# Optimization experiments

Hardware: AMD Instinct MI355X
Metric: run time of the kernel (lower is better)

Reference implementation:

```python
"""Two-layer hybrid decoder trunk (Hymba-style parallel head groups).

Each layer:
  h = RMSNorm(x)
  u = h @ W_in  (single combined projection, columns split among head groups)
    short gated conv group : B, C, X  -> B * causal_depthwise_conv3(C * X)
    sliding-window GQA group: q, k, v  -> rotary, window-128 banded attention with per-head sinks
  x = x + W_out( concat[ RMSNorm(conv_out), RMSNorm(attn_out) ] )
  x = x + CrossAttn( RMSNorm(x), RMSNorm(mem) )     (4 heads over 256 memory tokens)
  x = x + W_down( relu(RMSNorm(x) @ W_up) ** 2 )
final RMSNorm.

Inputs: x (BATCH, SEQ, D_MODEL) f32, mem (BATCH, 256, D_MODEL) f32,
        positions (BATCH, SEQ) int32, per-layer params stacked on a leading DEPTH axis.
Output: (BATCH, SEQ, D_MODEL).
"""
import math
import jax, jax.numpy as jnp
from jax import lax
import numpy as np

D_MODEL = 1024
BATCH = 4
SEQ = 4096
DEPTH = 2

N_MEM = 256
CONV_WIDTH_CH = D_MODEL // 2
CONV_K = 3
HEAD_DIM = 64
N_Q_HEADS = (D_MODEL // 2) // HEAD_DIM
N_KV_HEADS = 2
GROUP = N_Q_HEADS // N_KV_HEADS
ATTN_WIDTH = N_Q_HEADS * HEAD_DIM
KV_WIDTH = N_KV_HEADS * HEAD_DIM
WINDOW = 128
BLOCK = WINDOW
ROPE_THETA = 10000.0
N_X_HEADS = 4
X_HEAD_DIM = D_MODEL // N_X_HEADS
D_FF = 4 * D_MODEL
EPS = 1e-6
IN_COLS = 3 * CONV_WIDTH_CH + ATTN_WIDTH + 2 * KV_WIDTH


def rmsnorm(x, g):
    xf = x.astype(jnp.float32)
    y = xf * lax.rsqrt(jnp.mean(xf * xf, axis=-1, keepdims=True) + EPS)
    return (y * g.astype(jnp.float32)).astype(x.dtype)


def rotary_tables(positions, dtype):
    inv_freq = ROPE_THETA ** (-jnp.arange(0, HEAD_DIM, 2, dtype=jnp.float32) / HEAD_DIM)
    ang = positions.astype(jnp.float32)[..., None] * inv_freq
    return jnp.cos(ang)[:, :, None, :].astype(dtype), jnp.sin(ang)[:, :, None, :].astype(dtype)


def apply_rotary(t, cos, sin):
    t1, t2 = jnp.split(t, 2, axis=-1)
    return jnp.concatenate([t1 * cos - t2 * sin, t2 * cos + t1 * sin], axis=-1)


def causal_short_conv(u, w):
    s = u.shape[1]
    up = jnp.pad(u, ((0, 0), (CONV_K - 1, 0), (0, 0)))
    return sum(w[k] * up[:, k:k + s] for k in range(CONV_K))


def sliding_window_attention(q, k, v, sinks):
    b, s = q.shape[0], q.shape[1]
    nb = s // BLOCK
    qb = q.reshape(b, nb, BLOCK, N_KV_HEADS, GROUP, HEAD_DIM)
    kb = k.reshape(b, nb, BLOCK, N_KV_HEADS, HEAD_DIM)
    vb = v.reshape(b, nb, BLOCK, N_KV_HEADS, HEAD_DIM)

    def with_prev(t):
        prev = jnp.pad(t[:, :-1], ((0, 0), (1, 0), (0, 0), (0, 0), (0, 0)))
        return jnp.concatenate([prev, t], axis=2)

    kw, vw = with_prev(kb), with_prev(vb)
    scale = 1.0 / math.sqrt(HEAD_DIM)
    sc = jnp.einsum('bnqhgd,bnkhd->bnhgqk', qb, kw).astype(jnp.float32) * scale
    qi = jnp.arange(BLOCK)[:, None]
    ki = jnp.arange(2 * BLOCK)[None, :]
    diff = BLOCK + qi - ki
    band = (diff >= 0) & (diff < WINDOW)
    blk = jnp.arange(nb)[:, None, None]
    mask = band[None] & ((blk > 0) | (ki >= BLOCK)[None])
    sc = jnp.where(mask[None, :, None, None], sc, -jnp.inf)
    sink = sinks.astype(jnp.float32).reshape(N_KV_HEADS, GROUP)[None, None, :, :, None, None]
    m = jnp.maximum(jnp.max(sc, axis=-1, keepdims=True), sink)
    p = jnp.exp(sc - m)
    denom = jnp.sum(p, axis=-1, keepdims=True) + jnp.exp(sink - m)
    p = (p / denom).astype(v.dtype)
    o = jnp.einsum('bnhgqk,bnkhd->bnqhgd', p, vw)
    return o.reshape(b, s, ATTN_WIDTH)


def memory_cross_attention(h, memn, wq, wkv, wo):
    b, s, _ = h.shape
    q = (h @ wq).reshape(b, s, N_X_HEADS, X_HEAD_DIM)
    kv = memn @ wkv
    k, v = jnp.split(kv, 2, axis=-1)
    k = k.reshape(b, -1, N_X_HEADS, X_HEAD_DIM)
    v = v.reshape(b, -1, N_X_HEADS, X_HEAD_DIM)
    sc = jnp.einsum('bshd,bmhd->bhsm', q, k).astype(jnp.float32) / math.sqrt(X_HEAD_DIM)
    p = jax.nn.softmax(sc, axis=-1).astype(v.dtype)
    o = jnp.einsum('bhsm,bmhd->bshd', p, v).reshape(b, s, D_MODEL)
    return o @ wo


def setup_inputs(seed: int = 0) -> dict:
    key = jax.random.key(seed)
    ks = jax.random.split(key, 20)
    f32 = jnp.float32

    def nrm(k, shape, scale):
        return jax.random.normal(k, shape, f32) * scale

    def gain(k, shape):
        return 1.0 + 0.02 * jax.random.normal(k, shape, f32)

    return {
        "x": jax.random.normal(ks[0], (BATCH, SEQ, D_MODEL), f32),
        "mem": jax.random.normal(ks[1], (BATCH, N_MEM, D_MODEL), f32),
        "positions": jnp.broadcast_to(jnp.arange(SEQ, dtype=jnp.int32), (BATCH, SEQ)),
        "norm_mix_g": gain(ks[2], (DEPTH, D_MODEL)),
        "w_in": nrm(ks[3], (DEPTH, D_MODEL, IN_COLS), D_MODEL ** -0.5),
        "conv_w": nrm(ks[4], (DEPTH, CONV_K, CONV_WIDTH_CH), CONV_K ** -0.5),
        "sinks": nrm(ks[5], (DEPTH, N_Q_HEADS), 0.5),
        "gnorm_conv_g": gain(ks[6], (DEPTH, CONV_WIDTH_CH)),
        "gnorm_attn_g": gain(ks[7], (DEPTH, ATTN_WIDTH)),
        "w_out": nrm(ks[8], (DEPTH, CONV_WIDTH_CH + ATTN_WIDTH, D_MODEL), (CONV_WIDTH_CH + ATTN_WIDTH) ** -0.5),
        "norm_x_g": gain(ks[9], (DEPTH, D_MODEL)),
        "norm_mem_g": gain(ks[10], (DEPTH, D_MODEL)),
        "wx_q": nrm(ks[11], (DEPTH, D_MODEL, D_MODEL), D_MODEL ** -0.5),
        "wx_kv": nrm(ks[12], (DEPTH, D_MODEL, 2 * D_MODEL), D_MODEL ** -0.5),
        "wx_o": nrm(ks[13], (DEPTH, D_MODEL, D_MODEL), D_MODEL ** -0.5),
        "norm_mlp_g": gain(ks[14], (DEPTH, D_MODEL)),
        "w_up": nrm(ks[15], (DEPTH, D_MODEL, D_FF), D_MODEL ** -0.5),
        "w_down": nrm(ks[16], (DEPTH, D_FF, D_MODEL), D_FF ** -0.5),
        "final_g": gain(ks[17], (D_MODEL,)),
    }


def reference(x, mem, positions, norm_mix_g, w_in, conv_w, sinks, gnorm_conv_g,
              gnorm_attn_g, w_out, norm_x_g, norm_mem_g, wx_q, wx_kv, wx_o,
              norm_mlp_g, w_up, w_down, final_g):
    b, s, _ = x.shape
    cos, sin = rotary_tables(positions, x.dtype)
    splits = np.cumsum([CONV_WIDTH_CH, CONV_WIDTH_CH, CONV_WIDTH_CH, ATTN_WIDTH, KV_WIDTH]).tolist()
    for l in range(DEPTH):
        h = rmsnorm(x, norm_mix_g[l])
        u = h @ w_in[l]
        gb, gc, xc, q, k, v = jnp.split(u, splits, axis=-1)
        conv_out = gb * causal_short_conv(gc * xc, conv_w[l])
        q = apply_rotary(q.reshape(b, s, N_Q_HEADS, HEAD_DIM), cos, sin)
        k = apply_rotary(k.reshape(b, s, N_KV_HEADS, HEAD_DIM), cos, sin)
        v = v.reshape(b, s, N_KV_HEADS, HEAD_DIM)
        attn_out = sliding_window_attention(q, k, v, sinks[l])
        mixed = jnp.concatenate([rmsnorm(conv_out, gnorm_conv_g[l]),
                                 rmsnorm(attn_out, gnorm_attn_g[l])], axis=-1)
        x = x + mixed @ w_out[l]
        x = x + memory_cross_attention(rmsnorm(x, norm_x_g[l]), rmsnorm(mem, norm_mem_g[l]),
                                       wx_q[l], wx_kv[l], wx_o[l])
        hm = rmsnorm(x, norm_mlp_g[l])
        x = x + jnp.square(jax.nn.relu(hm @ w_up[l])) @ w_down[l]
    return rmsnorm(x, final_g)
```

## Files before the change

### kernel.hip

```cpp
#include <hip/hip_runtime.h>
#include <hip/hip_cooperative_groups.h>
#include <cstdio>
#include <cstdint>
namespace cg = cooperative_groups;

#ifndef REP0
#define REP0 1
#endif
#ifndef REP1
#define REP1 1
#endif
#ifndef REP2
#define REP2 1
#endif
#ifndef REP4
#define REP4 1
#endif
#ifndef REP5
#define REP5 1
#endif
#ifndef REP7
#define REP7 1
#endif
#ifndef FORCE_FALLBACK
// ... 259 lines not shown
        for (int ai = 0; ai < 2; ++ai)
#pragma unroll
            for (int m = 0; m < 4; ++m) {
                const int rl = ai * HALF + wr * 64 + m * 16 + fr;
                const f32x2 a = X[rl * 4 + 0], b = X[rl * 4 + 1], c = X[rl * 4 + 2], d = X[rl * 4 + 3];
                const float M = fmaxf(fmaxf(a.x, b.x), fmaxf(c.x, d.x));
                const float tot = a.y * __builtin_amdgcn_exp2f(a.x - M) + b.y * __builtin_amdgcn_exp2f(b.x - M) + c.y * __builtin_amdgcn_exp2f(c.x - M) + d.y * __builtin_amdgcn_exp2f(d.x - M);
                const float sc = __builtin_amdgcn_exp2f(mw[ai][m] - M) / tot;
                bf16_t* rowp = P + (size_t)(row0 + ai * HALF + m * 16) * ldc + col0;
#pragma unroll
                for (int bj = 0; bj < 2; ++bj) {
                    const f32x4 v0 = acc[ai][bj][m][0] * sc, v1 = acc[ai][bj][m][1] * sc;
                    u32x4 w; w.x = pk2(v0[0], v0[1]); w.y = pk2(v0[2], v0[3]); w.z = pk2(v1[0], v1[1]); w.w = pk2(v1[2], v1[3]);
                    *(u32x4*)(rowp + bj * HALF) = w;
                }
            }
        asm volatile("s_waitcnt lgkmcnt(0)" ::: "memory"); __builtin_amdgcn_s_barrier(); asm volatile("" ::: "memory");
    }
};

template <class Epi>
DI void gemm_phase(LAS unsigned char* lds, LAS unsigned char* scr, const Gemm g, const StaticOrder& S, const Epi& E) {
    int tid = threadIdx.x; asm volatile("" : "+v"(tid));
    const int wid = __builtin_amdgcn_readfirstlane(tid >> 6), lane = tid & 63, wr = wid >> 2, wc = wid & 3, fr = lane & 15, fq = lane >> 4;
    const int nt = g.K / BK;
    unsigned voffA[2], voffB[2];
#pragma unroll
    for (int i = 0; i < 2; ++i) { int R, C; stage_rc(tid * 16 + i * 8192, R, C); const int Rb = Epi::PERM ? ((R & ~31) + perm32(R & 31)) : R;
        voffA[i] = (unsigned)(R * g.lda + C) * 2u; voffB[i] = (unsigned)(Rb * g.ldb + C) * 2u; }
    const size_t kstep = (size_t)(BK * 2);
    const size_t hsA = (size_t)HALF * g.lda * 2, hsB = (size_t)HALF * g.ldb * 2;
    const unsigned ldsw = (unsigned)wid * 1024u;
    const int aoff = lds_byte(wr * 64 + fr, fq * 8), boff = lds_byte(wc * 32 + fr, fq * 8);
#define PG8_SA(b, h) (((b) * 2 + (h)) * HTB)
#define PG8_SB(b, h) ((4 + (b) * 2 + (h)) * HTB)
#define PG8_STAGE(bufoff, gbase, voff) do { _Pragma("unroll") for (int _i = 0; _i < 2; ++_i) \
        __builtin_amdgcn_global_load_lds((const unsigned*)((const char*)(gbase) + (voff)[_i]), (LAS unsigned*)(lds + (bufoff) + ldsw + _i * 8192), 16, 0, 0); } while (0)
#define PG8_LDA(dst, b, h) do { _Pragma("unroll") for (int m = 0; m < 4; ++m) _Pragma("unroll") for (int k = 0; k < 2; ++k) dst[m][k] = *(const LAS bf16x8*)(lds + PG8_SA(b, h) + aoff + m * 2048 + k * 1024); } while (0)
#define PG8_LDB(dst, b, h) do { _Pragma("unroll") for (int n = 0; n < 2; ++n) _Pragma("unroll") for (int k = 0; k < 2; ++k) dst[n][k] = *(const LAS bf16x8*)(lds + PG8_SB(b, h) + boff + n * 2048 + k * 1024); } while (0)
#define PG8_MMA(ai, bj, At, Bt) do { __builtin_amdgcn_s_setprio(1); _Pragma("unroll") for (int m = 0; m < 4; ++m) _Pragma("unroll") for (int n = 0; n < 2; ++n) _Pragma("unroll") for (int k = 0; k < 2; ++k) \
        acc[ai][bj][m][n] = __builtin_amdgcn_mfma_f32_16x16x32_bf16(Bt[n][k], At[m][k], acc[ai][bj][m][n], 0, 0, 0); __builtin_amdgcn_s_setprio(0); } while (0)
#define PG8_WAIT_V(n) asm volatile("s_waitcnt vmcnt(" #n ")" ::: "memory")
#define PG8_WAIT_L(n) asm volatile("s_waitcnt lgkmcnt(" #n ")" ::: "memory")
#define PG8_BAR __builtin_amdgcn_s_barrier()
#define PG8_SCHED __builtin_amdgcn_sched_barrier(0)
    Unit cur, nxt; int ui = 0;
    if (!S.next(0, cur)) return;
    Acc acc;
#pragma unroll
    for (int a = 0; a < 2; ++a)
#pragma unroll
        for (int b = 0; b < 2; ++b)
#pragma unroll
            for (int m = 0; m < 4; ++m)
#pragma unroll
                for (int n = 0; n < 2; ++n) acc[a][b][m][n] = (f32x4){0.f, 0.f, 0.f, 0.f};
    bf16x8 At[4][2], B0[2][2], B1[2][2];
    const char* cA = abase(g, cur); const char* cB = bbase(g, cur);
    PG8_STAGE(PG8_SB(0, 0), cB, voffB); PG8_STAGE(PG8_SB(0, 1), cB + hsB, voffB); PG8_STAGE(PG8_SA(0, 0), cA, voffA); PG8_STAGE(PG8_SA(0, 1), cA + hsA, voffA);
    if (wr == 1) PG8_BAR;
    PG8_WAIT_V(2); PG8_BAR;
    PG8_STAGE(PG8_SB(1, 0), cB + kstep, voffB); PG8_STAGE(PG8_SA(1, 0), cA + kstep, voffA); PG8_STAGE(PG8_SB(1, 1), cB + hsB + kstep, voffB);
    PG8_WAIT_V(6); PG8_BAR;
    for (;;) {
        const bool has_next = S.next(ui + 1, nxt);
        const char* nA = has_next ? abase(g, nxt) : cA; const char* nB = has_next ? bbase(g, nxt) : cB;
        for (int t = 0; t < nt; t += 2) {
            const bool last = (t == nt - 2);
            const char* a1 = cA + (size_t)(t + 1) * kstep;
            const char* a2 = last ? nA : cA + (size_t)(t + 2) * kstep; const char* b2 = last ? nB : cB + (size_t)(t + 2) * kstep;
            const char* a3 = a2 + kstep; const char* b3 = b2 + kstep;
            PG8_LDB(B0, 0, 0); PG8_LDB(B1, 0, 1); PG8_SCHED; PG8_LDA(At, 0, 0); PG8_STAGE(PG8_SA(1, 1), a1 + hsA, voffA);
            PG8_WAIT_V(8); PG8_WAIT_L(0); PG8_BAR; PG8_MMA(0, 0, At, B0); PG8_MMA(0, 1, At, B1); PG8_BAR; PG8_SCHED;
            PG8_LDA(At, 0, 1); PG8_STAGE(PG8_SB(0, 0), b2, voffB); PG8_STAGE(PG8_SB(0, 1), b2 + hsB, voffB); PG8_STAGE(PG8_SA(0, 0), a2, voffA);
            PG8_WAIT_V(8); PG8_WAIT_L(0); PG8_BAR; PG8_MMA(1, 0, At, B0); PG8_MMA(1, 1, At, B1); PG8_BAR; PG8_SCHED;
            PG8_LDB(B0, 1, 0); PG8_LDB(B1, 1, 1); PG8_SCHED; PG8_LDA(At, 1, 0); PG8_STAGE(PG8_SA(0, 1), a2 + hsA, voffA);
            PG8_WAIT_V(8); PG8_WAIT_L(0); PG8_BAR; PG8_MMA(0, 0, At, B0); PG8_MMA(0, 1, At, B1); PG8_BAR; PG8_SCHED;
            PG8_LDA(At, 1, 1); PG8_STAGE(PG8_SB(1, 0), b3, voffB); PG8_STAGE(PG8_SB(1, 1), b3 + hsB, voffB); PG8_STAGE(PG8_SA(1, 0), a3, voffA);
            PG8_WAIT_V(8); PG8_WAIT_L(0); PG8_BAR; PG8_MMA(1, 0, At, B0); PG8_MMA(1, 1, At, B1); PG8_BAR; PG8_SCHED;
        }
        if (wr == 0) PG8_BAR;
        E(acc, cur, wr, wc, fr, fq, scr);
        if (!has_next) break;
#pragma unroll
        for (int a = 0; a < 2; ++a)
#pragma unroll
            for (int b = 0; b < 2; ++b)
#pragma unroll
                for (int m = 0; m < 4; ++m)
#pragma unroll
                    for (int n = 0; n < 2; ++n) acc[a][b][m][n] = (f32x4){0.f, 0.f, 0.f, 0.f};
        cur = nxt; cA = nA; cB = nB; ++ui;
        if (wr == 1) PG8_BAR;
    }
    PG8_WAIT_V(0);
    PG8_BAR;
#undef PG8_SA
#undef PG8_SB
#undef PG8_STAGE
#undef PG8_LDA
#undef PG8_LDB
#undef PG8_MMA
#undef PG8_WAIT_V
#undef PG8_WAIT_L
#undef PG8_BAR
#undef PG8_SCHED
}
}

DI float wave_sum(float v) {
#pragma unroll
    for (int o = 1; o < 64; o <<= 1) v += __shfl_xor(v, o);
    return v;
}
struct TItem { const float* W; bf16_t* WT; const float* g; const float* g2; int K, N, rot_lo, rot_hi, item; };
DI void p0_item_load(const TItem& t, float (&v)[32], int lane) {
    const int nblk = t.N / 32, kb = t.item / nblk, nb = t.item % nblk, k0 = 64 * kb, n0 = 32 * nb;
    const int nc = lane & 7;
    const bool rot = n0 >= t.rot_lo && n0 < t.rot_hi;
    const int c0 = rot ? (n0 & ~63) + 32 * (nc >> 2) + ((n0 & 63) >> 1) + 4 * (nc & 3) : n0 + 4 * nc;
#pragma unroll
    for (int i = 0; i < 8; ++i) {
        const int k = k0 + 8 * i + (lane >> 3);
        float gv = 1.0f;
        if (t.g) gv = (t.g2 && k >= 512) ? t.g2[k - 512] : t.g[k];
        const f32x4 w = __builtin_nontemporal_load((const f32x4*)(t.W + (size_t)k * t.N + c0));
        v[4 * i + 0] = w[0] * gv; v[4 * i + 1] = w[1] * gv; v[4 * i + 2] = w[2] * gv; v[4 * i + 3] = w[3] * gv;
    }
}
DI void p0_item_finish(const TItem& t, const float (&v)[32], LAS float* scr, int lane) {
    const int nblk = t.N / 32, kb = t.item / nblk, nb = t.item % nblk, k0 = 64 * kb, n0 = 32 * nb;
    const int nc = lane & 7;
    const bool rot = n0 >= t.rot_lo && n0 < t.rot_hi;
    const int d0 = rot ? 8 * (nc & 3) + (nc >> 2) : 4 * nc, ds = rot ? 2 : 1;
#pragma unroll
    for (int i = 0; i < 8; ++i)
#pragma unroll
        for (int e = 0; e < 4; ++e) scr[(8 * i + (lane >> 3)) * 33 + d0 + e * ds] = v[4 * i + e];
    asm volatile("s_waitcnt lgkmcnt(0)" ::: "memory");
    const int c = lane & 7;
#pragma unroll
    for (int j = 0; j < 4; ++j) { const int n = (lane >> 3) + 8 * j; const LAS float* s = scr + (8 * c) * 33 + n;
        u32x4 o; o.x = pk2(s[0 * 33], s[1 * 33]); o.y = pk2(s[2 * 33], s[3 * 33]); o.z = pk2(s[4 * 33], s[5 * 33]); o.w = pk2(s[6 * 33], s[7 * 33]);
        *(u32x4*)(t.WT + (size_t)(n0 + n) * t.K + k0 + 8 * c) = o; }
    asm volatile("s_waitcnt lgkmcnt(0)" ::: "memory");
}

constexpr int SW_KOFF = 0, SW_KSTR = 272, SW_VOFF = 192 * 272, SW_VSTR = 320, SW_XOFF = SW_VOFF + 192 * 320;
static_assert(SW_XOFF + 2 * 32 * 8 * 4 <= RING_BYTES, "swa LDS");
DI int crow(int r, int hi) { return (r & 3) + 8 * (r >> 2) + 4 * hi; }
typedef short v4i16_t __attribute__((ext_vector_type(4)));
DI s16x4 vtr(LAS unsigned char* p) { return __builtin_bit_cast(s16x4, __builtin_amdgcn_ds_read_tr16_b64_v4i16((LAS v4i16_t*)p)); }

DI void swa_conv_unit(int unit, const bf16_t* U, bf16_t* MIX, const float* convw, const float* sinks, LAS unsigned char* lds) {
    int tid = threadIdx.x; asm volatile("" : "+v"(tid));
    const int lane = tid & 63, wid = __builtin_amdgcn_readfirstlane(tid >> 6);
    const int b = unit >> 6, qt = unit & 63, q0s = qt * 64, tok0 = b * SEQ + q0s;
#pragma unroll
    for (int it = 0; it < 6; ++it) {
        const int id = it * 512 + tid, key = id >> 4, ch = id & 15;
        u32x4 kv = {0u, 0u, 0u, 0u}, vv = {0u, 0u, 0u, 0u};
        if (q0s - 128 + key >= 0) { const bf16_t* rowp = U + (size_t)(tok0 - 128 + key) * INC; kv = *(const u32x4*)(rowp + 2048 + ch * 8); vv = *(const u32x4*)(rowp + 2176 + ch * 8); }
        *(LAS u32x4*)(lds + SW_KOFF + key * SW_KSTR + ch * 16) = kv;
        *(LAS u32x4*)(lds + SW_VOFF + key * SW_VSTR + ch * 16) = vv;
    }
    {
        const int c0 = lane * 8, t0 = tok0 + 8 * wid, s0 = q0s + 8 * wid;
        float w0[8], w1[8], w2[8], p2[8], p1[8];
#pragma unroll
        for (int e = 0; e < 8; ++e) { w0[e] = convw[c0 + e]; w1[e] = convw[512 + c0 + e]; w2[e] = convw[1024 + c0 + e]; p2[e] = 0.f; p1[e] = 0.f; }
        if (s0 >= 2) {
            const bf16_t* r2 = U + (size_t)(t0 - 2) * INC; const bf16_t* r1 = U + (size_t)(t0 - 1) * INC;
            const u32x4 gc2 = *(const u32x4*)(r2 + 512 + c0), xc2 = *(const u32x4*)(r2 + 1024 + c0), gc1 = *(const u32x4*)(r1 + 512 + c0), xc1 = *(const u32x4*)(r1 + 1024 + c0);
#pragma unroll
            for (int e = 0; e < 4; ++e) { p2[2 * e] = bf_lo(gc2[e]) * bf_lo(xc2[e]); p2[2 * e + 1] = bf_hi(gc2[e]) * bf_hi(xc2[e]); p1[2 * e] = bf_lo(gc1[e]) * bf_lo(xc1[e]); p1[2 * e + 1] = bf_hi(gc1[e]) * bf_hi(xc1[e]); }
        }
#pragma unroll 2
        for (int j = 0; j < 8; ++j) {
            const bf16_t* r = U + (size_t)(t0 + j) * INC;
            const u32x4 gb = *(const u32x4*)(r + c0), gc = *(const u32x4*)(r + 512 + c0), xc = *(const u32x4*)(r + 1024 + c0);
            float pc[8], o[8]; float ss = 0.f;
#pragma unroll
            for (int e = 0; e < 4; ++e) { pc[2 * e] = bf_lo(gc[e]) * bf_lo(xc[e]); pc[2 * e + 1] = bf_hi(gc[e]) * bf_hi(xc[e]); }
#pragma unroll
            for (int e = 0; e < 8; ++e) {
                const float cv = w0[e] * p2[e] + w1[e] * p1[e] + w2[e] * pc[e];
                const float gbv = (e & 1) ? bf_hi(gb[e >> 1]) : bf_lo(gb[e >> 1]);
                o[e] = gbv * cv; ss += o[e] * o[e];
            }
            ss = wave_sum(ss);
            const float rs = 1.0f / sqrtf(ss * (1.0f / 512.0f) + EPS);
            u32x4 w; w.x = pk2(o[0] * rs, o[1] * rs); w.y = pk2(o[2] * rs, o[3] * rs); w.z = pk2(o[4] * rs, o[5] * rs); w.w = pk2(o[6] * rs, o[7] * rs);
            *(u32x4*)(MIX + (size_t)(t0 + j) * D + c0) = w;
#pragma unroll
            for (int e = 0; e < 8; ++e) { p2[e] = p1[e]; p1[e] = pc[e]; }
        }
    }
    const int h = wid, kvh = h >> 2, r32 = lane & 31, hi = lane >> 5;
    const float sink2 = sinks[h] * LOG2E;
    __syncthreads();
    LAS float* X = (LAS float*)(lds + SW_XOFF);
    const int qq = (lane & 15) >> 2, pp = lane & 3, gg = (lane >> 4) & 1;
#pragma unroll 1
    for (int qs = 0; qs < 2; ++qs) {
        bf16x8 qf[4];
#pragma unroll
        for (int kb = 0; kb < 4; ++kb) qf[kb] = *(const bf16x8*)(U + (size_t)(tok0 + 32 * qs + r32) * INC + 1536 + h * 64 + 16 * kb + 8 * hi);
        f32x16 st[5];
#pragma unroll
        for (int kt = 0; kt < 5; ++kt) {
#pragma unroll
            for (int r = 0; r < 16; ++r) st[kt][r] = 0.f;
#pragma unroll
            for (int kb = 0; kb < 4; ++kb) {
                const bf16x8 kf = *(const LAS bf16x8*)(lds + SW_KOFF + (32 * (qs + kt) + r32) * SW_KSTR + (kvh * 64 + 16 * kb + 8 * hi) * 2);
                st[kt] = __builtin_amdgcn_mfma_f32_32x32x16_bf16(kf, qf[kb], st[kt], 0, 0, 0);
            }
        }
        float mx = sink2;
        const int kpos0 = q0s + 32 * qs - 128;
#pragma unroll
        for (int kt = 0; kt < 5; ++kt)
#pragma unroll
            for (int r = 0; r < 16; ++r) {
                const int kr = 32 * kt + crow(r, hi);
                const bool valid = (kr > r32) && (kr <= r32 + 128) && (kpos0 + kr >= 0);
                const float v = valid ? st[kt][r] : -INFINITY;
                st[kt][r] = v; mx = fmaxf(mx, v);
            }
        mx = fmaxf(mx, __shfl_xor(mx, 32));
        float sum = 0.f;
#pragma unroll
        for (int kt = 0; kt < 5; ++kt)
#pragma unroll
            for (int r = 0; r < 16; ++r) { const float p = __builtin_amdgcn_exp2f(st[kt][r] - mx); st[kt][r] = p; sum += p; }
        sum += __shfl_xor(sum, 32);
        sum += __builtin_amdgcn_exp2f(sink2 - mx);
        const float inv = 1.0f / sum;
        f32x16 o[2];
#pragma unroll
        for (int r = 0; r < 16; ++r) { o[0][r] = 0.f; o[1][r] = 0.f; }
#pragma unroll
        for (int kt = 0; kt < 5; ++kt)
#pragma unroll
            for (int s = 0; s < 2; ++s) {
                u32x4 pw; pw.x = pk2(st[kt][8 * s + 0], st[kt][8 * s + 1]); pw.y = pk2(st[kt][8 * s + 2], st[kt][8 * s + 3]); pw.z = pk2(st[kt][8 * s + 4], st[kt][8 * s + 5]); pw.w = pk2(st[kt][8 * s + 6], st[kt][8 * s + 7]);
                const bf16x8 pf = __builtin_bit_cast(bf16x8, pw);
#pragma unroll
                for (int dt = 0; dt < 2; ++dt) {
                    LAS unsigned char* vb = lds + SW_VOFF + (32 * (qs + kt) + 16 * s + 4 * hi + qq) * SW_VSTR + (kvh * 64 + 32 * dt + 16 * gg) * 2 + 8 * pp;
                    const s16x4 lo = vtr(vb), hi4 = vtr(vb + 8 * SW_VSTR);
                    const bf16x8 vf = __builtin_shufflevector(lo, hi4, 0, 1, 2, 3, 4, 5, 6, 7);
                    o[dt] = __builtin_amdgcn_mfma_f32_32x32x16_bf16(vf, pf, o[dt], 0, 0, 0);
                }
            }
        float ss = 0.f;
#pragma unroll
        for (int dt = 0; dt < 2; ++dt)
#pragma unroll
            for (int r = 0; r < 16; ++r) { o[dt][r] *= inv; ss += o[dt][r] * o[dt][r]; }
        ss += __shfl_xor(ss, 32);
        if (hi == 0) X[(qs * 32 + r32) * 8 + h] = ss;
        __syncthreads();
        const f32x4 xa = *(const LAS f32x4*)(X + (qs * 32 + r32) * 8), xb4 = *(const LAS f32x4*)(X + (qs * 32 + r32) * 8 + 4);
        const float tot = ((xa[0] + xa[1]) + (xa[2] + xa[3])) + ((xb4[0] + xb4[1]) + (xb4[2] + xb4[3]));
        const float rs = 1.0f / sqrtf(tot * (1.0f / 512.0f) + EPS);
        bf16_t* orow = MIX + (size_t)(tok0 + 32 * qs + r32) * D + 512 + h * 64 + 4 * hi;
#pragma unroll
        for (int dt = 0; dt < 2; ++dt)
#pragma unroll
            for (int g4 = 0; g4 < 4; ++g4) {
                u32x2 w; w.x = pk2(o[dt][4 * g4 + 0] * rs, o[dt][4 * g4 + 1] * rs); w.y = pk2(o[dt][4 * g4 + 2] * rs, o[dt][4 * g4 + 3] * rs);
                *(u32x2*)(orow + 32 * dt + 8 * g4) = w;
            }
    }
    __syncthreads();
}

#define XB_TMO      128
#define XB_XCNT(j)  (256  + 64 * (j))
#define XB_XSUB(j)  (1280 + 64 * (j))
#define XB_XGEN(j)  (2304 + 64 * (j))
#define XB_TOP      3328
#define XB_TOPGEN   3392
#define XCD_BAR_WORDS 3456
#define XB_SPIN_CAP (1u << 18)
DI unsigned xb_ld(unsigned* p)              { return __hip_atomic_load(p, __ATOMIC_RELAXED, __HIP_MEMORY_SCOPE_AGENT); }
DI unsigned xb_add(unsigned* p, unsigned v) { return __hip_atomic_fetch_add(p, v, __ATOMIC_RELAXED, __HIP_MEMORY_SCOPE_AGENT); }
DI unsigned xb_xcc_id() { return (unsigned)__builtin_amdgcn_s_getreg((3 << 11) | 20) & 0xFu; }
#define XB_SPIN(cond, bar) do { unsigned _sp = 0; while (cond) { __builtin_amdgcn_s_sleep(1); \
    if ((++_sp & 255u) == 0u) { if (xb_ld(&(bar)[XB_TMO])) break; if (_sp > XB_SPIN_CAP) { atomicAdd(&(bar)[XB_TMO], 1u); break; } } } } while (0)
struct XcdBarrier { unsigned* bar; unsigned x; volatile LAS unsigned* st; };
DI XcdBarrier xcd_barrier_post(unsigned* bar, volatile LAS unsigned* st) {
    XcdBarrier b; b.bar = bar; b.x = xb_xcc_id(); b.st = st;
    if (threadIdx.x == 0) st[4] = xb_add(&bar[XB_XCNT(b.x)], 1u);
    return b;
}
DI void team_barrier_at(unsigned* cnt, unsigned* bar, unsigned gen) {
    asm volatile("s_waitcnt vmcnt(0)" ::: "memory");
    __syncthreads();
    if (threadIdx.x == 0) {
        __builtin_amdgcn_s_waitcnt(0);
        (void)xb_add(cnt, 1u);
        const unsigned target = 4u * (gen + 1u);
        XB_SPIN(xb_ld(cnt) < target, bar);
        __builtin_amdgcn_fence(__ATOMIC_ACQUIRE, "agent");
        asm volatile("s_waitcnt vmcnt(0)" ::: "memory");
    }
    __syncthreads();
}
DI void team_barrier(unsigned* cnt, unsigned* bar, unsigned& gen) { team_barrier_at(cnt, bar, gen); ++gen; }
DI void guard_wait(unsigned* w, unsigned target, unsigned* bar) {
    if (threadIdx.x == 0) { XB_SPIN(xb_ld(w) < target, bar); }
    __syncthreads();
}
DI void xcd_barrier_complete(unsigned* bar, unsigned x, unsigned& nloc, unsigned& nx) {
    const unsigned G = gridDim.x * gridDim.y * gridDim.z;
    unsigned sum, cnt, mine, sp = 0u;
    for (;;) {
        sum = 0u; cnt = 0u; mine = 0u;
#pragma unroll
        for (unsigned j = 0; j < 16; ++j) { const unsigned c = xb_ld(&bar[XB_XCNT(j)]); sum += c; cnt += (c > 0u) ? 1u : 0u; mine = (j == x) ? c : mine; }
        if (sum == G) break;
        __builtin_amdgcn_s_sleep(1);
        if ((++sp & 255u) == 0u) { if (xb_ld(&bar[XB_TMO])) break; if (sp > XB_SPIN_CAP) { atomicAdd(&bar[XB_TMO], 1u); break; } }
    }
    nloc = mine > 0u ? mine : 1u; nx = cnt > 0u ? cnt : 1u;
}
DI void xcd_barrier(const XcdBarrier& b) {
    asm volatile("s_waitcnt vmcnt(0)" ::: "memory");
    __syncthreads();
    if (threadIdx.x == 0) {
        unsigned* bar = b.bar;
        __builtin_amdgcn_s_waitcnt(0);
        unsigned nloc = b.st[0], nx = b.st[1];
        if (nloc == 0u) { xcd_barrier_complete(bar, b.x, nloc, nx); b.st[0] = nloc; b.st[1] = nx; }
        const unsigned old = xb_add(&bar[XB_XSUB(b.x)], 1u);
        const unsigned gen = old / nloc;
        if (old + 1u == (gen + 1u) * nloc) {
            __builtin_amdgcn_fence(__ATOMIC_RELEASE, "agent");
            asm volatile("s_waitcnt vmcnt(0)" ::: "memory");
            const unsigned og = xb_add(&bar[XB_TOP], 1u);
            const unsigned tg = og / nx;
            if (og + 1u == (tg + 1u) * nx) xb_add(&bar[XB_TOPGEN], 1u);
            else XB_SPIN(xb_ld(&bar[XB_TOPGEN]) == tg, bar);
            __builtin_amdgcn_fence(__ATOMIC_ACQUIRE, "agent");
            xb_add(&bar[XB_XGEN(b.x)], 1u);
            asm volatile("s_waitcnt vmcnt(0)" ::: "memory");
        } else {
            XB_SPIN(xb_ld(&bar[XB_XGEN(b.x)]) == gen, bar);
            __builtin_amdgcn_fence(__ATOMIC_ACQUIRE, "agent");
            asm volatile("s_waitcnt vmcnt(0)" ::: "memory");
        }
    }
    __syncthreads();
}

DI int fill_rstd_table(const pg8::StaticOrder& S, const float* ssq, LAS unsigned char* scr) {
    pg8::Unit u0; const bool any = S.next(0, u0);
    int tid = threadIdx.x; asm volatile("" : "+v"(tid));
    if (any && tid < 256) ((LAS float*)(scr + 8192))[tid] = row_rstd(ssq, u0.pm * 256 + tid);
    __syncthreads();
    return any ? u0.pm : -1;
}

struct Args { const void* in[19]; float* out; unsigned char* ws; int ph_lo, ph_hi; };
constexpr int N_PHASES = 20;

__global__ void __launch_bounds__(512, 2) mk_fwd(Args args) {
    extern __shared__ __attribute__((aligned(16))) unsigned char lds_raw[];
    LAS unsigned char* lds = (LAS unsigned char*)lds_raw;
    LAS unsigned char* scr = lds + SCR_OFF;
    const int tid = threadIdx.x, lane = tid & 63, wid = __builtin_amdgcn_readfirstlane(tid >> 6);
    const int G = gridDim.x, bx = blockIdx.x;
    const int vcu = (G % 8 == 0) ? (bx % 8) * (G / 8) + bx / 8 : bx;
    const int gw = vcu * 8 + wid, NGW = G * 8;
    const int lo = args.ph_lo, hi = args.ph_hi;
#define IN(k) (lo <= (k) && (k) < hi)
#define SEAM(k) do { if (IN(k) && IN((k) + 1)) { xcd_barrier(bar); } } while (0)
#define TSEAM(k) do { if (IN(k) && IN((k) + 1)) { if (fast) team_barrier(tcnt, bar.bar, tgen); else xcd_barrier(bar); } } while (0)
    volatile LAS unsigned* MISC = (volatile LAS unsigned*)(lds + RING_BYTES);
    if (tid < 64) MISC[tid] = 0u;
    __syncthreads();
    XcdBarrier bar; bar.bar = (unsigned*)args.ws; bar.x = 0; bar.st = MISC + 8;
    if (hi - lo > 1) bar = xcd_barrier_post((unsigned*)args.ws, MISC + 8);

    const float* x_in = (const float*)args.in[0];
    const float* mem = (const float*)args.in[1];
    const int* positions = (const int*)args.in[2];
    const float* norm_mix_g = (const float*)args.in[3];
    const float* w_in = (const float*)args.in[4];
    const float* conv_w = (const float*)args.in[5];
    const float* sinks = (const float*)args.in[6];
    const float* gnorm_conv_g = (const float*)args.in[7];
    const float* gnorm_attn_g = (const float*)args.in[8];
    const float* w_out = (const float*)args.in[9];
    const float* norm_x_g = (const float*)args.in[10];
    const float* norm_mem_g = (const float*)args.in[11];
    const float* wx_q = (const float*)args.in[12];
    const float* wx_kv = (const float*)args.in[13];
    const float* wx_o = (const float*)args.in[14];
    const float* norm_mlp_g = (const float*)args.in[15];
    const float* w_up = (const float*)args.in[16];
    const float* w_down = (const float*)args.in[17];
    const float* final_g = (const float*)args.in[18];
    float* out = args.out;
    unsigned char* ws = args.ws;
    float* SSQ = (float*)(ws + WS_SSQ);
    bf16_t* XB = (bf16_t*)(ws + WS_XB);
    bf16_t* U = (bf16_t*)(ws + WS_U);
    bf16_t* MIX = (bf16_t*)(ws + WS_MIX);
    bf16_t* QX = (bf16_t*)out;
    bf16_t* PB = (bf16_t*)out;
    bf16_t* OX = (bf16_t*)out;
    bf16_t* HB = (bf16_t*)(ws + WS_H);
    bf16_t* MEMN = (bf16_t*)(ws + WS_MEMN);
    float* ROT = (float*)(ws + WS_ROT);
#define WPTR(l, off) ((bf16_t*)(ws + WS_W + (size_t)(l) * LW_STRIDE + (off)))
#define KVM(l) ((bf16_t*)(ws + WS_KMEM + (size_t)(l) * 4 * MiB))
    bf16_t* VPT = (bf16_t*)(ws + WS_VP);
    bf16_t* WPP = (bf16_t*)(ws + WS_VP + 8 * MiB);

        constexpr int I_IN = 16 * 72, I_SQ = 16 * 32, I_KV = 16 * 64, I_UP = 16 * 128, I_DN = 64 * 32;
        constexpr int I_LAYER = I_IN + I_SQ + I_KV + I_SQ + I_UP + I_DN;
        auto decode = [&](int it) -> TItem {
            const int l = it / I_LAYER; int r = it % I_LAYER;
            if (r < I_IN) return TItem{w_in + (size_t)l * D * INC, WPTR(l, LW_IN), norm_mix_g + l * D, nullptr, D, INC, 1536, 2176, r}; r -= I_IN;
            if (r < I_SQ) return TItem{w_out + (size_t)l * D * D, WPTR(l, LW_OUT), gnorm_conv_g + l * 512, gnorm_attn_g + l * 512, D, D, 0, 0, r}; r -= I_SQ;
            if (r < I_KV) return TItem{wx_kv + (size_t)l * D * 2 * D, WPTR(l, LW_KV), norm_mem_g + l * D, nullptr, D, 2 * D, 0, 0, r}; r -= I_KV;
            if (r < I_SQ) return TItem{wx_o + (size_t)l * D * D, WPTR(l, LW_O), nullptr, nullptr, D, D, 0, 0, r}; r -= I_SQ;
            if (r < I_UP) return TItem{w_up + (size_t)l * D * FF, WPTR(l, LW_UP), norm_mlp_g + l * D, nullptr, D, FF, 0, 0, r}; r -= I_UP;
            return TItem{w_down + (size_t)l * FF * D, WPTR(l, LW_DN), nullptr, nullptr, FF, D, 0, 0, r};
        };
    constexpr int NIF = 4;
    constexpr int O_OUT = I_IN, O_KV = O_OUT + I_SQ, O_O = O_KV + I_KV, O_UP = O_O + I_SQ, O_DN = O_UP + I_UP;
    constexpr int N_LATE = I_SQ + I_UP + I_UP, N_LATEB = I_DN, N_EARLY0 = I_LAYER - I_UP, N_EARLY = N_EARLY0 + I_IN + I_KV + I_SQ;
    auto early_it = [&](int e) -> int { const int e2 = e - N_EARLY0; return e < O_UP ? e : e < N_EARLY0 ? e + I_UP : e2 < I_IN ? I_LAYER + e2 : I_LAYER + O_KV + (e2 - I_IN); };
    auto late_it = [&](int j) -> int { return j < I_SQ ? I_LAYER + O_OUT + j : j < I_SQ + I_UP ? I_LAYER + O_UP + (j - I_SQ) : O_UP + (j - I_SQ - I_UP); };
    auto lateb_it = [&](int j) -> int { return I_LAYER + O_DN + j; };
    if (IN(0)) for (int rep = 0; rep < REP0; ++rep) {
        LAS float* tsc = (LAS float*)(lds + wid * 16384);
        {
            const int n_now = (G >= 256) ? N_EARLY : DEPTH * I_LAYER;
            for (int e = gw; e < n_now; e += NIF * NGW) {
                float v[NIF][32];
#pragma unroll
                for (int q = 0; q < NIF; ++q) { const int eq = e + q * NGW; if (eq < n_now) { const TItem t = decode(G >= 256 ? early_it(eq) : eq); p0_item_load(t, v[q], lane); } }
#pragma unroll
                for (int q = 0; q < NIF; ++q) { const int eq = e + q * NGW; if (eq < n_now) { const TItem t = decode(G >= 256 ? early_it(eq) : eq); p0_item_finish(t, v[q], tsc, lane); } }
            }
        }
        constexpr int NROWS = T + MROWS + DEPTH * D;
        for (int m0 = gw; m0 < NROWS; m0 += 2 * NGW) {
            f32x4 v[2][4];
#pragma unroll
            for (int q = 0; q < 2; ++q) {
                const int m = m0 + q * NGW;
                if (m < NROWS) {
                    const float* src = (m < T) ? x_in + (size_t)m * D : (m < T + MROWS) ? mem + (size_t)(m - T) * D : wx_q + (size_t)(m - T - MROWS) * D;
                    const f32x4* xr = (const f32x4*)src + lane;
#pragma unroll
                    for (int j = 0; j < 4; ++j) v[q][j] = __builtin_nontemporal_load(xr + 64 * j);
                }
            }
#pragma unroll
            for (int q = 0; q < 2; ++q) {
                const int m = m0 + q * NGW;
                if (m < NROWS) {
                    const bool isx = m < T, ismem = !isx && m < T + MROWS; const int row = isx ? m : ismem ? m - T : m - T - MROWS;
                    float rs = 1.0f;
                    if (isx || ismem) {
                        float s = 0.f;
#pragma unroll
                        for (int j = 0; j < 4; ++j) s += (v[q][j][0] * v[q][j][0] + v[q][j][1] * v[q][j][1]) + (v[q][j][2] * v[q][j][2] + v[q][j][3] * v[q][j][3]);
                        s = wave_sum(s);
                        if (ismem) rs = 1.0f / sqrtf(s * (1.0f / 1024.0f) + EPS);
                        else if (lane < 16) SSQ[(size_t)row * 16 + lane] = (lane == 0) ? s : 0.f;
                    } else rs = norm_x_g[row];
                    bf16_t* dst = isx ? XB + (size_t)row * D : ismem ? MEMN + (size_t)row * D : WPTR(row >> 10, LW_Q) + (size_t)(row & 1023) * D;
                    u32x2* o8 = (u32x2*)dst + lane;
#pragma unroll
                    for (int j = 0; j < 4; ++j) { u32x2 w; w.x = pk2(v[q][j][0] * rs, v[q][j][1] * rs); w.y = pk2(v[q][j][2] * rs, v[q][j][3] * rs); o8[64 * j] = w; }
                }
            }
        }
        for (int idx = (vcu * 512 + tid); idx < T * 32; idx += G * 512) {
            const int tok = idx >> 5, i = idx & 31;
            double f = 1.0; for (int k = 0; k < i; ++k) f *= 0.74989420933245582730;
            const float inv = (float)f;
            const float ang = (float)positions[tok] * inv;
            double rev = (double)ang * 0.15915494309189533577; rev -= __builtin_rint(rev);
            const float rv = (float)rev;
            f32x2 cs = {__builtin_amdgcn_cosf(rv), __builtin_amdgcn_sinf(rv)};
            *(f32x2*)(ROT + (size_t)idx * 2) = cs;
        }
    }
    SEAM(0);
    if (tid == 0) {
        unsigned fastv = 0u, xv = (unsigned)bx % 8u, offv = (unsigned)bx / 8u;
        if (hi - lo > 1 && G == 256) {
            unsigned npop = 0u, ok = 1u, below = 0u;
#pragma unroll
            for (unsigned j = 0; j < 16; ++j) { const unsigned c = xb_ld(&bar.bar[XB_XCNT(j)]); if (c) { ++npop; if (c != 32u) ok = 0u; if (j < bar.x) ++below; } }
            if (FORCE_FALLBACK == 0 && ok && npop == 8u && xb_ld(&bar.bar[XB_TMO]) == 0u) { fastv = 1u; xv = below; offv = MISC[12]; }
        }
        MISC[16] = fastv; MISC[17] = xv; MISC[18] = offv;
    }
    __syncthreads();
    const bool fast = MISC[16] != 0u;
    const int vx = (int)MISC[17], voff = (int)MISC[18];
    const int cc = (G % 8 == 0) ? voff * 8 + vx : bx;
    unsigned* tcnt = (unsigned*)args.ws + 4096 + (vx * 8 + (voff & 7)) * 64;
    unsigned tgen = 0u;
    unsigned* war3 = (unsigned*)args.ws + 8192; unsigned* war6 = (unsigned*)args.ws + 8192 + 64; unsigned* war8 = (unsigned*)args.ws + 8192 + 128; unsigned* war5 = (unsigned*)args.ws + 8192 + 192;

#pragma unroll 1
    for (int l = 0; l < DEPTH; ++l) {
        const int pb = 1 + 9 * l;
        if (IN(pb + 0)) for (int rep = 0; rep < REP1; ++rep) {
            { pg8::Gemm g = pg8::std_gemm(XB, WPTR(l, LW_IN), D, D, D, T / 256, INC / 256); pg8::StaticOrder S; S.init(T / 256, INC / 256, G, cc);
              pg8::EpiWin E{U, SSQ, ROT, fill_rstd_table(S, SSQ, scr), (fast && l > 0) ? war8 : nullptr, (unsigned)G * (unsigned)l, bar.bar}; pg8::gemm_phase(lds, scr, g, S, E); }
            if (l == 0) {
#pragma unroll 1
                for (int j = 0; j < 2; ++j) {
                    pg8::Gemm g = pg8::std_gemm(MEMN, WPTR(j, LW_KV), D, D, D, 4, 8); pg8::StaticOrder S; S.init(4, 8, G, (cc + 4 * G - 64 - 32 * j) % G);
                    pg8::EpiScale<0> E{KVM(j), 2 * D, nullptr, 1.0f}; pg8::gemm_phase(lds, scr, g, S, E);
                }
                if (G >= 256 && cc >= 128) {
                    int tid2 = threadIdx.x; asm volatile("" : "+v"(tid2));
                    const int lane2 = tid2 & 63, wid2 = __builtin_amdgcn_readfirstlane(tid2 >> 6);
                    LAS float* tsc2 = (LAS float*)(lds + wid2 * 16384);
                    const int lw = (cc - 128) * 8 + wid2, NLW = (G - 128) * 8;
#pragma unroll 1
                    for (int j0 = lw; j0 < N_LATE; j0 += NLW) {
                        float v[32];
                        const TItem t = decode(late_it(j0));
                        p0_item_load(t, v, lane2);
                        p0_item_finish(t, v, tsc2, lane2);
                    }
                    __syncthreads();
                }
            } else {
                if (fast) guard_wait(war6, (unsigned)G * (unsigned)l, bar.bar);
                { pg8::Gemm g{WPTR(l, LW_O), KVM(l) + D, 256, D, 2 * D, 16, 4, 4, 0, 256L * D, 256, 4, 256L * 2 * D, 0, 256}; pg8::StaticOrder S; S.init(16, 4, G, (cc + 4 * G - 64) % G);
                  pg8::EpiScale<0> E{VPT, D, nullptr, 1.0f}; pg8::gemm_phase(lds, scr, g, S, E); }
                if (fast) guard_wait(war5, (unsigned)G * (unsigned)l, bar.bar);
                { pg8::Gemm g{KVM(l), WPTR(l, LW_Q), 256, 2 * D, D, 16, 4, 4, 256L * 2 * D, 256, 0, 4, 0, 256, 256L * D}; pg8::StaticOrder S; S.init(16, 4, G, (cc + 4 * G - 128) % G);
                  pg8::EpiScale<0> E{WPP, D, nullptr, 1.0f}; pg8::gemm_phase(lds, scr, g, S, E); }
                if (l == 1 && G >= 256 && cc >= 192) {
                    int tid2 = threadIdx.x; asm volatile("" : "+v"(tid2));
                    const int lane2 = tid2 & 63, wid2 = __builtin_amdgcn_readfirstlane(tid2 >> 6);
                    LAS float* tsc2 = (LAS float*)(lds + wid2 * 16384);
                    const int lw = (cc - 192) * 8 + wid2, NLW = (G - 192) * 8;
#pragma unroll 1
                    for (int j0 = lw; j0 < N_LATEB; j0 += NLW) {
                        float v[32];
                        const TItem t = decode(lateb_it(j0));
                        p0_item_load(t, v, lane2);
                        p0_item_finish(t, v, tsc2, lane2);
                    }
                    __syncthreads();
                }
            }
        }
        SEAM(pb + 0);
        if (IN(pb + 1)) for (int rep = 0; rep < REP2; ++rep) {
            const int unit0 = fast ? ((8 * vx + (voff & 7)) * 4 + (voff >> 3)) : vcu;
            for (int unit = unit0; unit < NB * 64; unit += G) swa_conv_unit(unit, U, MIX, conv_w + l * 3 * 512, sinks + l * 8, lds);
        }
        if (l == 0 && IN(pb + 1)) {
            { pg8::Gemm g{WPTR(0, LW_O), KVM(0) + D, 256, D, 2 * D, 16, 4, 4, 0, 256L * D, 256, 4, 256L * 2 * D, 0, 256}; pg8::StaticOrder S; S.init(16, 4, G, cc);
              pg8::EpiScale<0> E{VPT, D, nullptr, 1.0f}; pg8::gemm_phase(lds, scr, g, S, E); }
            { pg8::Gemm g{KVM(0), WPTR(0, LW_Q), 256, 2 * D, D, 16, 4, 4, 256L * 2 * D, 256, 0, 4, 0, 256, 256L * D}; pg8::StaticOrder S; S.init(16, 4, G, (cc + 4 * G - 64) % G);
              pg8::EpiScale<0> E{WPP, D, nullptr, 1.0f}; pg8::gemm_phase(lds, scr, g, S, E); }
        }
        if (l == 0) SEAM(pb + 1); else TSEAM(pb + 1);
        if (IN(pb + 2)) {
            pg8::Gemm g = pg8::std_gemm(MIX, WPTR(l, LW_OUT), D, D, D, T / 256, 4); pg8::StaticOrder S; S.init(T / 256, 4, G, cc);
            if (l == 0) { pg8::EpiResid<0> E{x_in, out, XB, SSQ}; pg8::gemm_phase(lds, scr, g, S, E); } else { pg8::EpiResid<1> E{x_in, out, XB, SSQ}; pg8::gemm_phase(lds, scr, g, S, E); }
        }
        TSEAM(pb + 2);
        if (fast && tid == 0) (void)xb_add(war3, 1u);
        if (IN(pb + 3)) for (int rep = 0; rep < REP4; ++rep) {
            pg8::Gemm g{XB, WPP, D, D, D, T / 256, 4, 1, 256L * D, 0, 0, 16, (long)D * D, 0, 256L * D}; pg8::StaticOrder S; S.init(T / 256, 4, G, cc);
            pg8::EpiSoftmax E{PB, D, SSQ, XSCALE, fill_rstd_table(S, SSQ, scr)}; pg8::gemm_phase(lds, scr, g, S, E);
        }
        if (fast && tid == 0) (void)xb_add(war5, 1u);
        TSEAM(pb + 4);
        if (IN(pb + 6)) {
            pg8::Gemm g{PB, VPT, D, D, D, T / 256, 4, 1, 256L * D, 0, 0, 16, (long)D * D, 0, 256L * D}; pg8::StaticOrder S; S.init(T / 256, 4, G, cc);
            pg8::EpiResid<1> E{x_in, out, XB, SSQ}; pg8::gemm_phase(lds, scr, g, S, E);
        }
        if (fast) { if (IN(pb + 6) && IN(pb + 7)) { team_barrier(tcnt, bar.bar, tgen); if (tid == 0) (void)xb_add(war6, 1u); guard_wait(war3, (unsigned)G * (unsigned)(l + 1), bar.bar); } }
        else SEAM(pb + 6);
        if (IN(pb + 7)) for (int rep = 0; rep < REP7; ++rep) {
            pg8::Gemm g = pg8::std_gemm(XB, WPTR(l, LW_UP), D, D, D, T / 256, FF / 256); pg8::StaticOrder S; S.init(T / 256, FF / 256, G, cc);
            pg8::EpiScale<1> E{HB, FF, SSQ, 1.0f, fill_rstd_table(S, SSQ, scr)}; pg8::gemm_phase(lds, scr, g, S, E);
        }
        TSEAM(pb + 7);
        if (IN(pb + 8)) {
            pg8::Gemm g = pg8::std_gemm(HB, WPTR(l, LW_DN), FF, FF, FF, T / 256, 4); pg8::StaticOrder S; S.init(T / 256, 4, G, cc);
            if (l == DEPTH - 1) {
                if (fast) guard_wait(war6, (unsigned)G * (unsigned)DEPTH, bar.bar);
                if (fast) { pg8::EpiFinal E{out, XB, SSQ, final_g, tcnt, bar.bar, tgen}; pg8::gemm_phase(lds, scr, g, S, E); ++tgen; }
                else { pg8::EpiResid<2> E{x_in, out, XB, SSQ}; pg8::gemm_phase(lds, scr, g, S, E); }
            } else { pg8::EpiResid<1> E{x_in, out, XB, SSQ}; pg8::gemm_phase(lds, scr, g, S, E); }
        }
        if (fast) {
            if (l < DEPTH - 1 && IN(pb + 8) && IN(pb + 9)) { if (tid == 0) (void)xb_add(war8, 1u); team_barrier(tcnt, bar.bar, tgen); }
        } else SEAM(pb + 8);
    }
    if (IN(19) && !fast) {
        for (int m = gw; m < T; m += NGW) {
            const float rs = row_rstd(SSQ, m);
            f32x4* xr = (f32x4*)(out + (size_t)m * D) + lane; const f32x4* gr = (const f32x4*)final_g + lane;
#pragma unroll
            for (int j = 0; j < 4; ++j) { const f32x4 v = xr[64 * j], gv = gr[64 * j]; xr[64 * j] = v * rs * gv; }
        }
    }
#undef IN
#undef SEAM
#undef TSEAM
}

extern "C" void kernel_launch(void* const* d_in, const int* in_sizes, int n_in, void* d_out, int out_size, void* d_ws, size_t ws_size, hipStream_t stream) {
    static int grid = 0;
    if (grid == 0) {
        if (n_in != 19 || in_sizes[0] != T * D || out_size != T * D || ws_size < WS_END) { fprintf(stderr, "kernel_launch: unexpected shapes (n_in %d, in0 %d, out %d, ws %zu)\n", n_in, n_in > 0 ? in_sizes[0] : -1, out_size, ws_size); grid = -1; return; }
        int dev = 0, cus = 0, per_cu = 0;
        if (hipGetDevice(&dev) != hipSuccess || hipDeviceGetAttribute(&cus, hipDeviceAttributeMultiprocessorCount, dev) != hipSuccess) { grid = -1; return; }
        if (hipFuncSetAttribute((const void*)mk_fwd, hipFuncAttributeMaxDynamicSharedMemorySize, LDS_BYTES) != hipSuccess) { fprintf(stderr, "kernel_launch: hipFuncSetAttribute failed\n"); grid = -1; return; }
        if (hipOccupancyMaxActiveBlocksPerMultiprocessor(&per_cu, (const void*)mk_fwd, 512, LDS_BYTES) != hipSuccess || per_cu < 1) { fprintf(stderr, "kernel_launch: occupancy query failed (%d)\n", per_cu); (void)hipGetLastError(); grid = -1; return; }
        grid = cus * per_cu;
    }
    if (grid < 0) return;
    Args a{};
    for (int i = 0; i < 19; ++i) a.in[i] = d_in[i];
    a.out = (float*)d_out; a.ws = (unsigned char*)d_ws;
    if (hipMemsetAsync(d_ws, 0, 65536, stream) != hipSuccess) { fprintf(stderr, "kernel_launch: memset of barrier words failed\n"); return; }
#if MK_MULTI
    for (int p = 0; p < N_PHASES; ++p) {
        a.ph_lo = p; a.ph_hi = p + 1;
        hipLaunchKernelGGL(mk_fwd, dim3(grid), dim3(512), LDS_BYTES, stream, a);
    }
#else
    a.ph_lo = 0; a.ph_hi = N_PHASES;
    void* kargs[] = {&a};
    hipError_t e = hipLaunchCooperativeKernel((const void*)mk_fwd, dim3(grid), dim3(512), kargs, LDS_BYTES, stream);
    if (e != hipSuccess) fprintf(stderr, "cooperative launch failed: %s (grid %d)\n", hipGetErrorString(e), grid);
#endif
}
```

Baseline: 988.0 us.

## Specialize interior SWA tiles without masking and reschedule weight-transform items

Templates the sliding-window attention/conv unit on an EDGE flag so that query tiles away from the sequence start skip the bounds check on K/V loads and apply the causal and window mask only to the first and last key tiles. Interior tiles then do a plain max over the middle tiles. Separately, the weight pre-transform work items are reordered: the late layer-1 down-projection items that used to run inside the layer loop on spare CUs are removed, and the early/late item mapping is simplified. This shifts more weight conversion into phase 0 and changes how it overlaps with the gemm phases.

Result: no change. 983.0 us, median of 2 (-0.5%).

```diff
diff --git a/kernel.hip b/kernel.hip
--- a/kernel.hip
+++ b/kernel.hip
@@ -435,7 +435,7 @@
 typedef short v4i16_t __attribute__((ext_vector_type(4)));
 DI s16x4 vtr(LAS unsigned char* p) { return __builtin_bit_cast(s16x4, __builtin_amdgcn_ds_read_tr16_b64_v4i16((LAS v4i16_t*)p)); }
 
-DI void swa_conv_unit(int unit, const bf16_t* U, bf16_t* MIX, const float* convw, const float* sinks, LAS unsigned char* lds) {
+template <bool EDGE> DI void swa_conv_unit(int unit, const bf16_t* U, bf16_t* MIX, const float* convw, const float* sinks, LAS unsigned char* lds) {
     int tid = threadIdx.x; asm volatile("" : "+v"(tid));
     const int lane = tid & 63, wid = __builtin_amdgcn_readfirstlane(tid >> 6);
     const int b = unit >> 6, qt = unit & 63, q0s = qt * 64, tok0 = b * SEQ + q0s;
@@ -443,7 +443,7 @@
     for (int it = 0; it < 6; ++it) {
         const int id = it * 512 + tid, key = id >> 4, ch = id & 15;
         u32x4 kv = {0u, 0u, 0u, 0u}, vv = {0u, 0u, 0u, 0u};
-        if (q0s - 128 + key >= 0) { const bf16_t* rowp = U + (size_t)(tok0 - 128 + key) * INC; kv = *(const u32x4*)(rowp + 2048 + ch * 8); vv = *(const u32x4*)(rowp + 2176 + ch * 8); }
+        if (!EDGE || q0s - 128 + key >= 0) { const bf16_t* rowp = U + (size_t)(tok0 - 128 + key) * INC; kv = *(const u32x4*)(rowp + 2048 + ch * 8); vv = *(const u32x4*)(rowp + 2176 + ch * 8); }
         *(LAS u32x4*)(lds + SW_KOFF + key * SW_KSTR + ch * 16) = kv;
         *(LAS u32x4*)(lds + SW_VOFF + key * SW_VSTR + ch * 16) = vv;
     }
@@ -502,15 +502,28 @@
         }
         float mx = sink2;
         const int kpos0 = q0s + 32 * qs - 128;
-#pragma unroll
-        for (int kt = 0; kt < 5; ++kt)
+        if constexpr (EDGE) {
+#pragma unroll
+            for (int kt = 0; kt < 5; ++kt)
+#pragma unroll
+                for (int r = 0; r < 16; ++r) {
+                    const int kr = 32 * kt + crow(r, hi);
+                    const bool valid = (kr > r32) && (kr <= r32 + 128) && (kpos0 + kr >= 0);
+                    const float v = valid ? st[kt][r] : -INFINITY;
+                    st[kt][r] = v; mx = fmaxf(mx, v);
+                }
+        } else {
 #pragma unroll
             for (int r = 0; r < 16; ++r) {
-                const int kr = 32 * kt + crow(r, hi);
-                const bool valid = (kr > r32) && (kr <= r32 + 128) && (kpos0 + kr >= 0);
-                const float v = valid ? st[kt][r] : -INFINITY;
-                st[kt][r] = v; mx = fmaxf(mx, v);
-            }
+                const int c = crow(r, hi);
+                const float v0 = (c > r32) ? st[0][r] : -INFINITY, v4 = (c <= r32) ? st[4][r] : -INFINITY;
+                st[0][r] = v0; st[4][r] = v4; mx = fmaxf(mx, fmaxf(v0, v4));
+            }
+#pragma unroll
+            for (int kt = 1; kt < 4; ++kt)
+#pragma unroll
+                for (int r = 0; r < 16; ++r) mx = fmaxf(mx, st[kt][r]);
+        }
         mx = fmaxf(mx, __shfl_xor(mx, 32));
         float sum = 0.f;
 #pragma unroll
@@ -716,21 +729,19 @@
             return TItem{w_down + (size_t)l * FF * D, WPTR(l, LW_DN), nullptr, nullptr, FF, D, 0, 0, r};
         };
     constexpr int NIF = 4;
-    constexpr int O_OUT = I_IN, O_KV = O_OUT + I_SQ, O_O = O_KV + I_KV, O_UP = O_O + I_SQ, O_DN = O_UP + I_UP;
-    constexpr int N_LATE = I_SQ + I_UP + I_UP, N_LATEB = I_DN, N_EARLY0 = I_LAYER - I_UP, N_EARLY = N_EARLY0 + I_IN + I_KV + I_SQ;
-    auto early_it = [&](int e) -> int { const int e2 = e - N_EARLY0; return e < O_UP ? e : e < N_EARLY0 ? e + I_UP : e2 < I_IN ? I_LAYER + e2 : I_LAYER + O_KV + (e2 - I_IN); };
-    auto late_it = [&](int j) -> int { return j < I_SQ ? I_LAYER + O_OUT + j : j < I_SQ + I_UP ? I_LAYER + O_UP + (j - I_SQ) : O_UP + (j - I_SQ - I_UP); };
-    auto lateb_it = [&](int j) -> int { return I_LAYER + O_DN + j; };
+    constexpr int N_EARLY = I_LAYER + I_IN + I_KV + I_SQ, N_LATE = I_SQ + I_UP + I_DN;
+    auto early_it = [&](int e) -> int { const int e1 = e - I_LAYER; return e < I_LAYER ? e : I_LAYER + (e1 < I_IN ? e1 : e1 + I_SQ); };
+    auto late_it = [&](int j) -> int { return I_LAYER + I_IN + (j < I_SQ ? j : j + I_KV + I_SQ); };
     if (IN(0)) for (int rep = 0; rep < REP0; ++rep) {
         LAS float* tsc = (LAS float*)(lds + wid * 16384);
         {
-            const int n_now = (G >= 256) ? N_EARLY : DEPTH * I_LAYER;
+            const int n_now = (G >= 256) ? N_EARLY : N_EARLY + N_LATE;
             for (int e = gw; e < n_now; e += NIF * NGW) {
                 float v[NIF][32];
 #pragma unroll
-                for (int q = 0; q < NIF; ++q) { const int eq = e + q * NGW; if (eq < n_now) { const TItem t = decode(G >= 256 ? early_it(eq) : eq); p0_item_load(t, v[q], lane); } }
-#pragma unroll
-                for (int q = 0; q < NIF; ++q) { const int eq = e + q * NGW; if (eq < n_now) { const TItem t = decode(G >= 256 ? early_it(eq) : eq); p0_item_finish(t, v[q], tsc, lane); } }
+                for (int q = 0; q < NIF; ++q) { const int eq = e + q * NGW; if (eq < n_now) { const TItem t = decode(eq < N_EARLY ? early_it(eq) : late_it(eq - N_EARLY)); p0_item_load(t, v[q], lane); } }
+#pragma unroll
+                for (int q = 0; q < NIF; ++q) { const int eq = e + q * NGW; if (eq < n_now) { const TItem t = decode(eq < N_EARLY ? early_it(eq) : late_it(eq - N_EARLY)); p0_item_finish(t, v[q], tsc, lane); } }
             }
         }
         constexpr int NROWS = T + MROWS + DEPTH * D;
@@ -830,26 +841,15 @@
                 if (fast) guard_wait(war5, (unsigned)G * (unsigned)l, bar.bar);
                 { pg8::Gemm g{KVM(l), WPTR(l, LW_Q), 256, 2 * D, D, 16, 4, 4, 256L * 2 * D, 256, 0, 4, 0, 256, 256L * D}; pg8::StaticOrder S; S.init(16, 4, G, (cc + 4 * G - 128) % G);
                   pg8::EpiScale<0> E{WPP, D, nullptr, 1.0f}; pg8::gemm_phase(lds, scr, g, S, E); }
-                if (l == 1 && G >= 256 && cc >= 192) {
-                    int tid2 = threadIdx.x; asm volatile("" : "+v"(tid2));
-                    const int lane2 = tid2 & 63, wid2 = __builtin_amdgcn_readfirstlane(tid2 >> 6);
-                    LAS float* tsc2 = (LAS float*)(lds + wid2 * 16384);
-                    const int lw = (cc - 192) * 8 + wid2, NLW = (G - 192) * 8;
-#pragma unroll 1
-                    for (int j0 = lw; j0 < N_LATEB; j0 += NLW) {
-                        float v[32];
-                        const TItem t = decode(lateb_it(j0));
-                        p0_item_load(t, v, lane2);
-                        p0_item_finish(t, v, tsc2, lane2);
-                    }
-                    __syncthreads();
-                }
             }
         }
         SEAM(pb + 0);
         if (IN(pb + 1)) for (int rep = 0; rep < REP2; ++rep) {
             const int unit0 = fast ? ((8 * vx + (voff & 7)) * 4 + (voff >> 3)) : vcu;
-            for (int unit = unit0; unit < NB * 64; unit += G) swa_conv_unit(unit, U, MIX, conv_w + l * 3 * 512, sinks + l * 8, lds);
+            for (int unit = unit0; unit < NB * 64; unit += G) {
+                if ((unit & 63) >= 2) swa_conv_unit<false>(unit, U, MIX, conv_w + l * 3 * 512, sinks + l * 8, lds);
+                else swa_conv_unit<true>(unit, U, MIX, conv_w + l * 3 * 512, sinks + l * 8, lds);
+            }
         }
         if (l == 0 && IN(pb + 1)) {
             { pg8::Gemm g{WPTR(0, LW_O), KVM(0) + D, 256, D, 2 * D, 16, 4, 4, 0, 256L * D, 256, 4, 256L * 2 * D, 0, 256}; pg8::StaticOrder S; S.init(16, 4, G, cc);
```
